# Optimization experiments

Hardware: AMD Instinct MI355X
Metric: run time of the kernel (lower is better)

Reference implementation:

```python
import jax, jax.numpy as jnp
from jax import lax
import numpy as np

D_MODEL = 1024
BATCH = 4
SEQ = 8192
DEPTH = 4

GRID_W = 64
CTX_LEN = 256
N_MIXERS = 4
D_FF = -(-8 * D_MODEL // (3 * 256)) * 256
DEEPNORM_ALPHA = (2 * DEPTH) ** 0.25
DEEPNORM_BETA = (8 * DEPTH) ** -0.25
LN_EPS = 1e-5
RMS_EPS = 1e-6
ROPE_BASE = 10000.0
CHUNK = 64
NEG_INF = -1e30

RET_HEADS = 4
RET_DK = D_MODEL // RET_HEADS
RET_DV = 2 * RET_DK
NA_HEADS = 16
NA_DH = D_MODEL // NA_HEADS
NA_WIN_ROWS = 8
NA_WIN_COLS = 16
NA_QBLOCK_W = 16
NA_BAND_W = NA_QBLOCK_W + NA_WIN_COLS
MLA_HEADS = 16
MLA_NOPE = 64
MLA_ROPE = 32
MLA_V = 64
MLA_Q_LORA = 512
MLA_KV_LORA = 256
MLA_QBLOCK = 128
HG_EXPAND = 128
HG_HEADS = D_MODEL // HG_EXPAND
HG_DI = D_MODEL // HG_HEADS
HG_FDIM = HG_HEADS * HG_EXPAND


def layer_norm(x, g, b):
    xf = x.astype(jnp.float32)
    xc = xf - jnp.mean(xf, -1, keepdims=True)
    var = jnp.mean(xc * xc, -1, keepdims=True)
    return (xc * lax.rsqrt(var + LN_EPS) * g.astype(jnp.float32) + b.astype(jnp.float32)).astype(x.dtype)


def rms_norm(x, g=None):
    xf = x.astype(jnp.float32)
    y = xf * lax.rsqrt(jnp.mean(xf * xf, -1, keepdims=True) + RMS_EPS)
    if g is not None:
        y = y * g.astype(jnp.float32)
    return y.astype(x.dtype)


def modulate(h, shift, scale):
    return h * (1 + scale) + shift


def axial_rope(n_tokens, rot_dim):
    t = jnp.arange(n_tokens)
    rows = (t // GRID_W).astype(jnp.float32)
    cols = (t % GRID_W).astype(jnp.float32)
    n_freq = rot_dim // 4
    inv = ROPE_BASE ** (-jnp.arange(n_freq, dtype=jnp.float32) / n_freq)
    ang = jnp.concatenate([rows[:, None] * inv, cols[:, None] * inv], -1)
    return jnp.cos(ang)[:, None, :], jnp.sin(ang)[:, None, :]


def apply_rope(x, cos, sin):
    x1, x2 = jnp.split(x.astype(jnp.float32), 2, axis=-1)
    return jnp.concatenate([x1 * cos - x2 * sin, x1 * sin + x2 * cos], -1).astype(x.dtype)


def chunk_gla(q, k, v, log_f, s0):
    B, H, L, dk = q.shape
    dv = v.shape[-1]
    n = L // CHUNK

    def to_chunks(a):
        return a.astype(jnp.float32).reshape(B, H, n, CHUNK, a.shape[-1]).transpose(2, 0, 1, 3, 4)

    mask = jnp.tril(jnp.ones((CHUNK, CHUNK), bool))

    def step(S, inp):
        qi, ki, vi, gi = inp
        b = jnp.cumsum(gi, axis=-2)
        b_last = b[..., -1:, :]
        q_d = qi * jnp.exp(b)
        att = jnp.where(mask, jnp.einsum('bhtk,bhsk->bhts', q_d, ki * jnp.exp(-b)), 0.0)
        o = jnp.einsum('bhts,bhsv->bhtv', att, vi) + jnp.einsum('bhtk,bhkv->bhtv', q_d, S)
        S_new = jnp.exp(b_last[..., 0, :])[..., None] * S + jnp.einsum('bhsk,bhsv->bhkv', ki * jnp.exp(b_last - b), vi)
        return S_new, o

    S_fin, oc = lax.scan(step, s0, (to_chunks(q), to_chunks(k), to_chunks(v), to_chunks(log_f)))
    return oc.transpose(1, 2, 0, 3, 4).reshape(B, H, L, dv), S_fin


def bidirectional_scan(ctx_terms, lat_terms):
    qc, kcf, kcb, vc, gcf, gcb = ctx_terms
    ql, klf, klb, vl, glf, glb = lat_terms
    B, H, _, dk = qc.shape
    s0 = jnp.zeros((B, H, dk, vc.shape[-1]), jnp.float32)
    flip = lambda t: jnp.flip(t, axis=2)
    o_cf, s_cf = chunk_gla(qc, kcf, vc, gcf, s0)
    o_cb, s_cb = chunk_gla(flip(qc), flip(kcb), flip(vc), flip(gcb), s0)
    o_lf, _ = chunk_gla(ql, klf, vl, glf, s_cf)
    o_lb, _ = chunk_gla(flip(ql), flip(klb), flip(vl), flip(glb), s_cb)
    return o_cf + flip(o_cb), o_lf + flip(o_lb)


def retention_mixer(a_ctx, a_lat, w_in, decay_param, w_out, want_ctx):
    B, L, _ = a_lat.shape
    hk, hv = RET_HEADS * RET_DK, RET_HEADS * RET_DV
    log_gamma = -jnp.exp(decay_param.astype(jnp.float32))

    def project(a, rope):
        n = a.shape[1]
        q, k, v, g = jnp.split(a @ w_in, [hk, 2 * hk, 2 * hk + hv], axis=-1)
        q = q.reshape(B, n, RET_HEADS, RET_DK)
        k = k.reshape(B, n, RET_HEADS, RET_DK)
        if rope is not None:
            q, k = apply_rope(q, *rope), apply_rope(k, *rope)
        k = k * RET_DK ** -0.5
        v = v.reshape(B, n, RET_HEADS, RET_DV)
        decay = lambda lg: jnp.broadcast_to(lg[None, :, None, None], (B, RET_HEADS, n, RET_DK))
        qh, kh, vh = (t.transpose(0, 2, 1, 3) for t in (q, k, v))
        return (qh, kh, kh, vh, decay(log_gamma[0]), decay(log_gamma[1])), g

    ctx_terms, g_ctx = project(a_ctx, None)
    lat_terms, g_lat = project(a_lat, axial_rope(L, RET_DK))
    o_ctx, o_lat = bidirectional_scan(ctx_terms, lat_terms)

    def readout(o, g):
        n = o.shape[2]
        y = rms_norm(o).transpose(0, 2, 1, 3).reshape(B, n, hv).astype(g.dtype)
        return (jax.nn.silu(g) * y) @ w_out

    return (readout(o_ctx, g_ctx) if want_ctx else None), readout(o_lat, g_lat)


def neighbourhood_mixer(a_ctx, a_lat, w_qkv, rpb, w_out, want_ctx):
    B, L, _ = a_lat.shape
    Lc = a_ctx.shape[1]
    rows = L // GRID_W
    wr = min(NA_WIN_ROWS, rows)
    scale = NA_DH ** -0.5
    q, k, v = jnp.split(a_lat @ w_qkv, 3, axis=-1)
    grid = lambda t: t.reshape(B, rows, GRID_W, NA_HEADS, NA_DH)
    q, k, v = grid(q * scale), grid(k), grid(v)
    qc, kc, vc = (t.reshape(B, Lc, NA_HEADS, NA_DH) for t in jnp.split(a_ctx @ w_qkv, 3, axis=-1))

    n_cb = GRID_W // NA_QBLOCK_W
    band0 = np.clip(np.arange(n_cb) * NA_QBLOCK_W - NA_WIN_COLS // 2, 0, GRID_W - NA_BAND_W)
    kcol = band0[:, None] + np.arange(NA_BAND_W)
    qcol = np.arange(GRID_W).reshape(n_cb, NA_QBLOCK_W)
    wstart = np.clip(qcol - NA_WIN_COLS // 2, 0, GRID_W - NA_WIN_COLS)
    kc3 = kcol[:, None, :]
    col_ok = (kc3 >= wstart[..., None]) & (kc3 < wstart[..., None] + NA_WIN_COLS)
    c_idx = np.clip(kc3 - qcol[..., None] + NA_WIN_COLS - 1, 0, 2 * NA_WIN_COLS - 2)

    def row(r):
        rs = jnp.clip(r - wr // 2, 0, rows - wr)
        qr = lax.dynamic_index_in_dim(q, r, axis=1, keepdims=False).reshape(B, n_cb, NA_QBLOCK_W, NA_HEADS, NA_DH)
        kb = lax.dynamic_slice_in_dim(k, rs, wr, axis=1)[:, :, kcol]
        vb = lax.dynamic_slice_in_dim(v, rs, wr, axis=1)[:, :, kcol]
        r_idx = rs + jnp.arange(wr) - r + NA_WIN_ROWS - 1
        bias = rpb[:, r_idx[None, None, :, None], c_idx[:, :, None, :]]
        s_lat = jnp.einsum('bnqhd,brnkhd->bhnqrk', qr, kb).astype(jnp.float32) + bias[None].astype(jnp.float32)
        s_lat = jnp.where(col_ok[:, :, None, :], s_lat, NEG_INF).reshape(B, NA_HEADS, n_cb, NA_QBLOCK_W, wr * NA_BAND_W)
        s_ctx = jnp.einsum('bnqhd,bchd->bhnqc', qr, kc).astype(jnp.float32)
        p = jax.nn.softmax(jnp.concatenate([s_lat, s_ctx], -1), -1).astype(v.dtype)
        p_lat = p[..., :wr * NA_BAND_W].reshape(B, NA_HEADS, n_cb, NA_QBLOCK_W, wr, NA_BAND_W)
        o = jnp.einsum('bhnqrk,brnkhd->bnqhd', p_lat, vb) + jnp.einsum('bhnqc,bchd->bnqhd', p[..., wr * NA_BAND_W:], vc)
        return o.reshape(B, GRID_W, NA_HEADS * NA_DH)

    o_lat = lax.map(row, jnp.arange(rows)).transpose(1, 0, 2, 3).reshape(B, L, NA_HEADS * NA_DH)
    y_ctx = None
    if want_ctx:
        s = jnp.einsum('bqhd,bkhd->bhqk', qc * scale, kc).astype(jnp.float32)
        p = jax.nn.softmax(s, -1).astype(vc.dtype)
        y_ctx = jnp.einsum('bhqk,bkhd->bqhd', p, vc).reshape(B, Lc, NA_HEADS * NA_DH) @ w_out
    return y_ctx, o_lat @ w_out


def mla_mixer(a_ctx, a_lat, w_down, q_norm, kv_norm, w_uq, w_ukv, w_out, want_ctx):
    B, L, _ = a_lat.shape
    scale = (MLA_NOPE + MLA_ROPE) ** -0.5

    def project(a, rope):
        n = a.shape[1]
        cq, ckv, kr = jnp.split(a @ w_down, [MLA_Q_LORA, MLA_Q_LORA + MLA_KV_LORA], axis=-1)
        q = (rms_norm(cq, q_norm) @ w_uq).reshape(B, n, MLA_HEADS, MLA_NOPE + MLA_ROPE)
        kv = (rms_norm(ckv, kv_norm) @ w_ukv).reshape(B, n, MLA_HEADS, MLA_NOPE + MLA_V)
        q_nope, q_rope = jnp.split(q, [MLA_NOPE], axis=-1)
        k_nope, v = jnp.split(kv, [MLA_NOPE], axis=-1)
        kr = kr[:, :, None, :]
        if rope is not None:
            q_rope, kr = apply_rope(q_rope, *rope), apply_rope(kr, *rope)
        q = jnp.concatenate([q_nope, q_rope], -1) * scale
        k = jnp.concatenate([k_nope, jnp.broadcast_to(kr, (B, n, MLA_HEADS, MLA_ROPE))], -1)
        return q, k, v

    qc, kc, vc = project(a_ctx, None)
    ql, kl, vl = project(a_lat, axial_rope(L, MLA_ROPE))
    k_all = jnp.concatenate([kc, kl], axis=1)
    v_all = jnp.concatenate([vc, vl], axis=1)

    def attend(qb, keys, vals):
        s = jnp.einsum('bqhd,bkhd->bhqk', qb, keys).astype(jnp.float32)
        p = jax.nn.softmax(s, -1).astype(vals.dtype)
        return jnp.einsum('bhqk,bkhd->bqhd', p, vals)

    nb = L // MLA_QBLOCK
    qblocks = ql.reshape(B, nb, MLA_QBLOCK, MLA_HEADS, MLA_NOPE + MLA_ROPE).transpose(1, 0, 2, 3, 4)
    o = lax.map(lambda qb: attend(qb, k_all, v_all), qblocks)
    o_lat = o.transpose(1, 0, 2, 3, 4).reshape(B, L, MLA_HEADS * MLA_V)
    y_ctx = attend(qc, kc, vc).reshape(B, -1, MLA_HEADS * MLA_V) @ w_out if want_ctx else None
    return y_ctx, o_lat @ w_out


def hgrn2_mixer(a_ctx, a_lat, w_in, lower_bounds, norm_g, w_out, layer_idx, want_ctx):
    B = a_lat.shape[0]
    lb_soft = jax.nn.softmax(lower_bounds.astype(jnp.float32), axis=0)
    lb = (jnp.cumsum(lb_soft, axis=0) - lb_soft[0])[layer_idx]

    def project(a):
        n = a.shape[1]
        q, f_f, f_b, i, g = jnp.split(a @ w_in, [HG_FDIM, 2 * HG_FDIM, 3 * HG_FDIM, 3 * HG_FDIM + HG_HEADS * HG_DI], axis=-1)
        heads = lambda t, d: t.reshape(B, n, HG_HEADS, d).transpose(0, 2, 1, 3)
        q = heads(jax.nn.silu(q), HG_EXPAND) * HG_EXPAND ** -0.5

        def gate(f):
            forget = lb + (1 - lb) * jax.nn.sigmoid(f.astype(jnp.float32))
            return heads(1 - forget, HG_EXPAND), heads(jnp.log(forget), HG_EXPAND)

        kf, gf = gate(f_f)
        kb, gb = gate(f_b)
        return (q, kf, kb, heads(i, HG_DI), gf, gb), g
# ... rest of the reference not shown
```

## Files before the change

kernel.hip:

```cpp
#include <hip/hip_runtime.h>
#include <hip/hip_cooperative_groups.h>
#include <cstdio>
#include <cstdint>
namespace cg = cooperative_groups;

#define DI __device__ __forceinline__
DI int tid_() { int t = threadIdx.x; asm volatile("" : "+v"(t)); return t; }
typedef unsigned short bf16_t;
typedef short bf16x8 __attribute__((ext_vector_type(8)));
typedef short s16x4 __attribute__((ext_vector_type(4)));
typedef float f32x4 __attribute__((ext_vector_type(4)));
typedef float f32x16 __attribute__((ext_vector_type(16)));
typedef unsigned u32x4 __attribute__((ext_vector_type(4)));
typedef unsigned u32x2 __attribute__((ext_vector_type(2)));

constexpr int NTHR = 512;
constexpr int T_ALL = 33792, PB = 8448, LC = 256, LL = 8192, DM = 1024, FF = 2816;
constexpr float ALPHA = 1.681792830507429f;
constexpr float LOG2E = 1.4426950408889634f;
constexpr size_t MiB = 1048576;

struct Params {
  const float *x, *c, *ctx, *cctx, *ada_w, *ada_b, *ln_g, *ln_b, *w13, *w2;
  const float *ret_w_in, *ret_decay, *ret_w_out, *na_w_qkv, *na_rpb, *na_w_out;
// ... 49 lines not shown
}
DI int clampi(int v, int lo, int hi) { return v < lo ? lo : (v > hi ? hi : v); }
DI float* hrow(float* hlat, float* hctx, int t) { const int b = t / PB, p = t - b * PB; return p < LC ? hctx + (size_t)(b * LC + p) * DM : hlat + (size_t)(b * LL + p - LC) * DM; }
DI const float* hrowc(const float* hlat, const float* hctx, int t) { const int b = t / PB, p = t - b * PB; return p < LC ? hctx + (size_t)(b * LC + p) * DM : hlat + (size_t)(b * LL + p - LC) * DM; }
DI int modvec(int t) { const int b = t / PB, p = t - b * PB; return p < LC ? 4 : b; }

template <int MODE> DI int srccol(int n) {
  if (MODE == 0) return n;
  if (MODE == 1) { const int c = n >> 5, s = (n >> 4) & 1, i = n & 15; return s * FF + 16 * c + i; }
  if (MODE == 2) { if (n >= 2048) return n; const int w = n & 255, j = w >> 1, s = w & 1; return (n & ~255) + s * 128 + j; }
  if (MODE == 3) { const int h = n / 96, w = n - h * 96; if (w < 64) return n; const int wp = w - 64, j = wp >> 1, s = wp & 1; return h * 96 + 64 + s * 16 + j; }
  if (MODE == 4) { if (n < 1024) return (n >> 6) * 128 + (n & 63); const int m = n - 1024; return (m >> 6) * 128 + 64 + (m & 63); }
  if (MODE == 5) return n < 800 ? n : -1;
  return n;
}
template <int MODE>
DI void convert_w(const float* __restrict__ src, int Nsrc, int K, bf16_t* __restrict__ dst, int Ndst, const float* __restrict__ kscale, float* ldsf) {
  const int tid = threadIdx.x, tn = Ndst / 64, tk = K / 64;
  for (int tile = blockIdx.x; tile < tn * tk; tile += gridDim.x) {
    const int n0 = (tile % tn) * 64, k0 = (tile / tn) * 64;
    __syncthreads();
    for (int e = tid; e < 4096; e += NTHR) {
      const int kk = e >> 6, nn = e & 63, sc = srccol<MODE>(n0 + nn);
      float v = sc >= 0 ? src[(size_t)(k0 + kk) * Nsrc + sc] : 0.f;
      if (kscale) v *= kscale[k0 + kk];
      ldsf[kk * 65 + nn] = v;
    }
    __syncthreads();
    { const int nn = tid >> 3, kc = tid & 7; const float* lp = ldsf + (kc * 8) * 65 + nn;
      u32x4 o; o.x = pk2(lp[0], lp[65]); o.y = pk2(lp[130], lp[195]); o.z = pk2(lp[260], lp[325]); o.w = pk2(lp[390], lp[455]);
      *(u32x4*)(dst + (size_t)(n0 + nn) * K + k0 + kc * 8) = o; }
  }
}

DI void ada_phase(const Params& p, float* ldsf) {
  const int tid = threadIdx.x, lane = tid & 63, w = tid >> 6;
  float* mods = (float*)(p.ws + OFF_MODS);
  __syncthreads();
  for (int e = tid; e < 5120; e += NTHR) { const int mv = e >> 10, k = e & 1023; const float cv = mv < 4 ? p.c[mv * 1024 + k] : p.cctx[k]; ldsf[e] = siluf(cv); }
  __syncthreads();
  float* red = ldsf + 5120;
  for (int item = blockIdx.x; item < 4 * 96; item += gridDim.x) {
// ... 64 lines not shown
#define PG8_LAS __attribute__((address_space(3)))
typedef unsigned short bf16_t;
typedef short bf16x8 __attribute__((ext_vector_type(8)));
typedef float f32x4 __attribute__((ext_vector_type(4)));
typedef unsigned u32x4 __attribute__((ext_vector_type(4)));
constexpr int BM = 256, BK = 64, HALF = 128, HTB = HALF * BK * 2  , STAGE_BYTES = 8 * HTB, NXCD = 8, WGM = 8;

__host__ __device__ __forceinline__ int lds_byte(int r, int c) { const int st = (r >> 4) * 2 + (c >> 5), rr = r & 15, cc = c & 31, ob = rr * 64 + cc * 2; return st * 1024 + (ob ^ (((ob >> 9) & 1) << 5)); }
__host__ __device__ __forceinline__ void stage_rc(int b, int& R, int& C) { const int st = b / 1024, sb = b % 1024, swz = sb ^ (((sb >> 9) & 1) << 5); R = (st >> 1) * 16 + swz / 64; C = (st & 1) * 32 + (swz % 64) / 2; }
__host__ __device__ __forceinline__ int perm32(int rho) { const int n = rho >> 4, i = rho & 15; return 8 * (i >> 2) + 4 * n + (i & 3); }

struct Unit { int pm, pn; };
struct Gemm { const bf16_t* A; const bf16_t* Bt; int M, N, K; };

struct StaticOrder {
    int nM, nN, nwg, G, c;
    __host__ __device__ void init(int M, int N, int G_, int c_) { nM = M / BM; nN = N / BM; nwg = nM * nN; G = G_; c = c_; }
    __host__ __device__ bool next(int i, Unit& u) const {
        const long L = (long)i * G + c; if (L >= nwg) return false;
        int wgid = (int)L; { const int q = nwg / NXCD, r = nwg % NXCD, xcd = wgid % NXCD, off = wgid / NXCD; wgid = (xcd < r ? xcd * (q + 1) : r * (q + 1) + (xcd - r) * q) + off; }
        const int nig = WGM * nN, gid = wgid / nig, fm = gid * WGM, gsz = (nM - fm) < WGM ? (nM - fm) : WGM;
        u.pm = fm + ((wgid % nig) % gsz); u.pn = (wgid % nig) / gsz; return true;
    }
    __device__ __forceinline__ void a_ready(const Unit&) const {}
    __device__ __forceinline__ void done(const Unit&) const {}
};
template <class Epi, class Sched, bool ALIGN_EPI = false, bool SP2 = false>
__device__ __forceinline__ void gemm_phase(PG8_LAS unsigned char* lds, const Gemm g, const Sched& S, const Epi& E) {
    const int tid = tid_(), wid = __builtin_amdgcn_readfirstlane(tid >> 6), lane = tid & 63, wr = wid >> 2, wc = wid & 3, fr = lane & 15, fq = lane >> 4;
    const int K = g.K, nt = K / BK;
    unsigned voffA[2], voffB[2];
#pragma unroll
    for (int i = 0; i < 2; ++i) { int R, C; stage_rc(tid * 16 + i * 8192, R, C); const int Rb = Epi::PERM ? ((R & ~31) + perm32(R & 31)) : R;
        voffA[i] = (unsigned)(R * K + C) * 2u; voffB[i] = (unsigned)(Rb * K + C) * 2u; }
    const size_t kstep = (size_t)(BK * 2);
    const size_t hstep = (size_t)HALF * K * 2;
    const size_t tstep = 2 * hstep;
// ... 107 lines not shown
}

template <class E4> struct EpiWrap { static constexpr bool PERM = false, AFTER_DRAIN = false; E4 e;
  DI void operator()(const f32x4 (&acc)[2][2][4][2], const pg8::Unit& u, int wr, int wc, int fr, int fq) const {
#pragma unroll
    for (int ai = 0; ai < 2; ++ai)
#pragma unroll
      for (int m = 0; m < 4; ++m) { const int row = u.pm * 256 + ai * 128 + wr * 64 + m * 16 + fr;
#pragma unroll
        for (int bj = 0; bj < 2; ++bj) { const int col = u.pn * 256 + bj * 128 + wc * 32 + 4 * fq;
          if constexpr (E4::PAIR) e.pair(row, ((col - 4 * fq) >> 1) + 4 * fq, acc[ai][bj][m][0], acc[ai][bj][m][1]);
          else { e(row, col, acc[ai][bj][m][0]); e(row, col + 16, acc[ai][bj][m][1]); } }
        asm volatile("" ::: "memory"); }
  } };
template <class E4>
DI void big_gemm(const bf16_t* A, const bf16_t* W, int M, int N, int K, const E4& e4, char* lds) {
  __syncthreads();
  pg8::Gemm g{A, W, M, N, K}; pg8::StaticOrder S; S.init(M, N, (int)gridDim.x, (int)blockIdx.x); EpiWrap<E4> E{e4};
  pg8::gemm_phase<EpiWrap<E4>, pg8::StaticOrder, true, true>((PG8_LAS unsigned char*)lds, g, S, E);
  __syncthreads();
}
struct GemmArgs { const bf16_t* A; int lda; const bf16_t* W; int ldw; int M, N, K; };
constexpr int LDT = 72;
template <bool TRANS, class Epi>
DI void gemm_phase(const GemmArgs g, const Epi epi, char* lds) {
  const int tid = threadIdx.x, lane = tid & 63, w = tid >> 6, wm = w & 3, wn = w >> 2, g4 = lane >> 4, l16 = lane & 15;
  const int nN = g.N / 128, ntiles = (g.M / 256) * nN, nk = g.K / 64;
  bf16_t* As = (bf16_t*)lds; bf16_t* Bs = As + 256 * LDT;
  for (int tile = blockIdx.x; tile < ntiles; tile += gridDim.x) {
    const int pm = tile / nN, pn = tile - pm * nN;
    const bf16_t* Ag = g.A + (size_t)(pm * 256) * g.lda; const bf16_t* Wg = g.W + (size_t)(pn * 128) * g.ldw;
    f32x4 acc[4][4];
#pragma unroll
// ... 121 lines not shown
    float mrow = -1e30f, lsum = 0.f;
    auto qk = [&](int buf, f32x16 (&s)[2]) { const bf16_t* Kc = Ks + buf * KB;
#pragma unroll
      for (int j = 0; j < 2; ++j) {
#pragma unroll
        for (int i = 0; i < 16; ++i) s[j][i] = 0.f;
#pragma unroll
        for (int ks = 0; ks < 6; ++ks) { const bf16x8 kf = *(const bf16x8*)(Kc + (32 * j + c) * KLD + ks * 16 + hh * 8); s[j] = mfma32(kf, qf[ks], s[j]); }
      } };
    auto smpv = [&](int buf, f32x16 (&s)[2]) { const bf16_t* Vc = Vs + buf * VB;
      float mx = s[0][0];
#pragma unroll
      for (int j = 0; j < 2; ++j)
#pragma unroll
        for (int i = 0; i < 16; ++i) mx = fmaxf(mx, s[j][i]);
      mx = fmaxf(mx, __shfl_xor(mx, 32));
      const float mnew = fmaxf(mrow, mx), alpha = __builtin_amdgcn_exp2f(mrow - mnew); mrow = mnew;
      float ps = 0.f;
#pragma unroll
      for (int j = 0; j < 2; ++j)
#pragma unroll
        for (int i = 0; i < 16; ++i) { s[j][i] = __builtin_amdgcn_exp2f(s[j][i] - mnew); ps += s[j][i]; }
      lsum = lsum * alpha + ps;
#pragma unroll
      for (int i = 0; i < 16; ++i) { oacc[0][i] *= alpha; oacc[1][i] *= alpha; }
#pragma unroll
      for (int j = 0; j < 2; ++j)
#pragma unroll
        for (int sx = 0; sx < 2; ++sx) {
          const bf16x8 pf = pack8(s[j][8 * sx], s[j][8 * sx + 1], s[j][8 * sx + 2], s[j][8 * sx + 3], s[j][8 * sx + 4], s[j][8 * sx + 5], s[j][8 * sx + 6], s[j][8 * sx + 7]);
#pragma unroll
          for (int dt = 0; dt < 2; ++dt) { const bf16_t* vp = Vc + (32 * dt + c) * VLD + 32 * j + 16 * sx + 4 * hh;
            const bf16x8 vf = cat44(*(const s16x4*)vp, *(const s16x4*)(vp + 8)); oacc[dt] = mfma32(vf, pf, oacc[dt]); }
        } };
    __syncthreads();
    gload(0); lstore(0); gload(1); lstore(1); if (nkt > 2) gload(2);
    __syncthreads();
    f32x16 sA[2], sB[2];
    qk(0, sA);
    int b0 = 0, b1 = 1, b2 = 2;
// ... 6 lines not shown
      if (kt + 3 < nkt) { lstore(b0); if (kt + 4 < nkt) gload(kt + 4); }
      if (kt + 2 < nkt) qk(b2, sA);
      smpv(b1, sB);
      { const int t0 = b0; b0 = b2; b2 = b1; b1 = t0; }
    }
    lsum += __shfl_xor(lsum, 32); const float inv = 1.f / lsum;
    bf16_t* op = o + (tokbase + qbase + w * 32 + c) * 1024 + h * 64 + 4 * hh;
#pragma unroll
    for (int dt = 0; dt < 2; ++dt)
#pragma unroll
      for (int rg = 0; rg < 4; ++rg) st4bf(op + 32 * dt + 8 * rg, (f32x4){oacc[dt][4 * rg] * inv, oacc[dt][4 * rg + 1] * inv, oacc[dt][4 * rg + 2] * inv, oacc[dt][4 * rg + 3] * inv});
  }
}

constexpr int NKC = 72, NVC = 264;
template <bool CTX>
DI void na_wave(const bf16_t* __restrict__ Q, const bf16_t* __restrict__ K, const bf16_t* __restrict__ vT, bf16_t* __restrict__ o, const float* rpb  ,
                const bf16_t* Kc, const bf16_t* Vc  , int b, int h, int r, int n, int lane) {
  constexpr int NT = CTX ? 16 : 32;
  const int g = lane >> 4, l16 = lane & 15; const size_t tokbase = (size_t)b * PB;
  const int qpos = CTX ? (n * 16 + l16) : (LC + r * 64 + n * 16 + l16);
  const int rs = clampi(r - 4, 0, 120), band0 = clampi(16 * n - 8, 0, 32);
  const bf16_t* qp = Q + (tokbase + qpos) * 1024 + h * 64 + g * 8;
  const bf16x8 q0 = *(const bf16x8*)qp, q1 = *(const bf16x8*)(qp + 32);
  f32x4 S[NT];
#pragma unroll
  for (int kt = 0; kt < NT; ++kt) {
    f32x4 s;
    if (!CTX && kt < 16) {
      const int kpos = LC + (rs + (kt >> 1)) * 64 + band0 + 16 * (kt & 1) + l16;
      const bf16_t* kp = K + (tokbase + kpos) * 1024 + h * 64 + g * 8;
      s = mfma16(*(const bf16x8*)kp, q0, (f32x4){0.f, 0.f, 0.f, 0.f}); s = mfma16(*(const bf16x8*)(kp + 32), q1, s);
      const int qcol = 16 * n + l16, wstart = clampi(qcol - 8, 0, 48); const float* bp = rpb + (rs + (kt >> 1) - r + 7) * 31;
#pragma unroll
      for (int rr = 0; rr < 4; ++rr) { const int kcol = band0 + 16 * (kt & 1) + 4 * g + rr; const bool ok = kcol >= wstart && kcol < wstart + 16;
        s[rr] = ok ? (s[rr] + bp[clampi(kcol - qcol + 15, 0, 30)]) * LOG2E : -1e30f; }
    } else {
      const bf16_t* kp = Kc + (16 * (CTX ? kt : kt - 16) + l16) * NKC + g * 8;
      s = mfma16(*(const bf16x8*)kp, q0, (f32x4){0.f, 0.f, 0.f, 0.f}); s = mfma16(*(const bf16x8*)(kp + 32), q1, s);
      s = s * LOG2E;
    }
    S[kt] = s;
    if ((kt & 3) == 3) asm volatile("" ::: "memory");
  }
  float mx = S[0][0];
#pragma unroll
  for (int kt = 0; kt < NT; ++kt) mx = fmaxf(fmaxf(fmaxf(mx, S[kt][0]), fmaxf(S[kt][1], S[kt][2])), S[kt][3]);
  mx = fmaxf(mx, __shfl_xor(mx, 16)); mx = fmaxf(mx, __shfl_xor(mx, 32));
  float ls = 0.f;
#pragma unroll
  for (int kt = 0; kt < NT; ++kt)
#pragma unroll
    for (int rr = 0; rr < 4; ++rr) { S[kt][rr] = __builtin_amdgcn_exp2f(S[kt][rr] - mx); ls += S[kt][rr]; }
  ls += __shfl_xor(ls, 16); ls += __shfl_xor(ls, 32);
  f32x4 O[4];
#pragma unroll
  for (int dt = 0; dt < 4; ++dt) O[dt] = (f32x4){0.f, 0.f, 0.f, 0.f};
  const bf16_t* vb = vT + ((size_t)(b * 16 + h) * 64 + l16) * PB;
#pragma unroll
  for (int kk = 0; kk < NT / 2; ++kk) {
    const bf16x8 pf = pack8(S[2 * kk][0], S[2 * kk][1], S[2 * kk][2], S[2 * kk][3], S[2 * kk + 1][0], S[2 * kk + 1][1], S[2 * kk + 1][2], S[2 * kk + 1][3]);
    if (!CTX && kk < 8) {
      const int pos0 = LC + (rs + kk) * 64 + band0 + 4 * g;
#pragma unroll
      for (int dt = 0; dt < 4; ++dt) { const bf16_t* vp = vb + (size_t)(dt * 16) * PB + pos0; const bf16x8 vf = cat44(*(const s16x4*)vp, *(const s16x4*)(vp + 16)); O[dt] = mfma16(vf, pf, O[dt]); }
    } else {
      const int pos0 = 32 * (CTX ? kk : kk - 8) + 4 * g;
#pragma unroll
      for (int dt = 0; dt < 4; ++dt) { const bf16_t* vp = Vc + (dt * 16 + l16) * NVC + pos0; const bf16x8 vf = cat44(*(const s16x4*)vp, *(const s16x4*)(vp + 16)); O[dt] = mfma16(vf, pf, O[dt]); }
    }
    if ((kk & 1) == 1) asm volatile("" ::: "memory");
  }
  const float inv = 1.f / ls; bf16_t* op = o + (tokbase + qpos) * 1024 + h * 64 + 4 * g;
#pragma unroll
  for (int dt = 0; dt < 4; ++dt) st4bf(op + 16 * dt, O[dt] * inv);
}
DI void na_attn_phase(const Params& p, char* lds) {
  const bf16_t* Q = (const bf16_t*)(p.ws + N_Q); const bf16_t* K = (const bf16_t*)(p.ws + N_K); const bf16_t* vT = (const bf16_t*)(p.ws + N_VT); bf16_t* o = (bf16_t*)(p.ws + OFF_A);
  bf16_t* Kc = (bf16_t*)lds; bf16_t* Vc = Kc + 256 * NKC; float* rl = (float*)(Vc + 64 * NVC);
  const int tid = threadIdx.x, lane = tid & 63, w = tid >> 6;
  for (int item = blockIdx.x; item < 256; item += gridDim.x) {
    const int qtr = item & 3, h = (item >> 2) & 15, b = item >> 6; const size_t tokbase = (size_t)b * PB;
    __syncthreads();
#pragma unroll
    for (int i = 0; i < 4; ++i) { const int e = tid + NTHR * i; const int key = e >> 3, kc = e & 7; *(u32x4*)(Kc + key * NKC + kc * 8) = *(const u32x4*)(K + (tokbase + key) * 1024 + h * 64 + kc * 8); }
#pragma unroll
    for (int i = 0; i < 4; ++i) { const int e = tid + NTHR * i; const int d = e >> 5, pc = e & 31; *(u32x4*)(Vc + d * NVC + pc * 8) = *(const u32x4*)(vT + ((size_t)(b * 16 + h) * 64 + d) * PB + pc * 8); }
    for (int e = tid; e < 465; e += NTHR) rl[e] = p.na_rpb[h * 465 + e];
    __syncthreads();
#pragma unroll 1
    for (int j = 0; j < 16; ++j) { const int qi = j * 8 + w; int ln = lane; asm volatile("" : "+v"(ln)); na_wave<false>(Q, K, vT, o, rl, Kc, Vc, b, h, qtr * 32 + (qi >> 2), qi & 3, ln); }
    if (w < 4) na_wave<true>(Q, K, vT, o, rl, Kc, Vc, b, h, 0, qtr * 4 + w, lane);
  }
}

template <int DK> struct ScanLds { static constexpr int QLD = DK + 8, TLD = 72;
  static constexpr int OFF_QD = 0, OFF_KD = OFF_QD + 64 * QLD * 2, OFF_VT = OFF_KD + 64 * QLD * 2, OFF_ATT = OFF_VT + 64 * TLD * 2, OFF_ST = OFF_ATT + 64 * TLD * 2, OFF_EB = OFF_ST + 64 * QLD * 2, OFF_QS = OFF_EB + DK * 4, TOTAL = OFF_QS + 8 * DK * 4; };
DI int scan_pos(int dir, int i, int tl) { if (dir == 0) return i * 64 + tl; return i < 4 ? 255 - (i * 64 + tl) : 8447 - ((i - 4) * 64 + tl); }
DI bf16x8 gather8(const bf16_t* p, int stride) {
  const unsigned a0 = p[0], a1 = p[stride], a2 = p[2 * stride], a3 = p[3 * stride], a4 = p[4 * stride], a5 = p[5 * stride], a6 = p[6 * stride], a7 = p[7 * stride];
  u32x4 r; r.x = a0 | (a1 << 16); r.y = a2 | (a3 << 16); r.z = a4 | (a5 << 16); r.w = a6 | (a7 << 16); return __builtin_bit_cast(bf16x8, r);
}

template <int DK, bool HG>
DI void scan_phase(const Params& p, char* lds) {
  typedef ScanLds<DK> L;
  bf16_t* Qd = (bf16_t*)(lds + L::OFF_QD); bf16_t* Kd = (bf16_t*)(lds + L::OFF_KD); bf16_t* Vt = (bf16_t*)(lds + L::OFF_VT);
// ... 196 lines not shown
            const unsigned tg = og / nx;
            if (og + 1u == (tg + 1u) * nx) xb_add(&bar[XB_TOPGEN], 1u);
            else XB_SPIN(xb_ld(&bar[XB_TOPGEN]) == tg, bar);
            __builtin_amdgcn_fence(__ATOMIC_ACQUIRE, "agent");
            xb_add(&bar[XB_XGEN(b.x)], 1u);
            asm volatile("s_waitcnt vmcnt(0)" ::: "memory");
        } else {
            XB_SPIN(xb_ld(&bar[XB_XGEN(b.x)]) == gen, bar);
            __builtin_amdgcn_fence(__ATOMIC_ACQUIRE, "agent");
            asm volatile("s_waitcnt vmcnt(0)" ::: "memory");
        }
    }
    __syncthreads();
}

constexpr int LDS_BYTES = ScanLds<256>::TOTAL > pg8::STAGE_BYTES ? ScanLds<256>::TOTAL : pg8::STAGE_BYTES;
static_assert(LDS_BYTES <= 163840, "LDS");
static_assert(LDS_BYTES >= (256 + 128) * LDT * 2 && LDS_BYTES >= 3 * 64 * (KLD + VLD) * 2 && LDS_BYTES >= (5120 + 8 * 5 * 64) * 4, "LDS phases");

DI void ffn_and_ln(const Params& p, const XcdBarrier& xb, char* lds, int layer, const bf16_t* w13, const bf16_t* w2) {
  const float* mods = (const float*)(p.ws + OFF_MODS); float* hctx = (float*)(p.ws + OFF_HCTX); bf16_t* a = (bf16_t*)(p.ws + OFF_A); bf16_t* U = (bf16_t*)(p.ws + F_U);
  { EpiSwiglu e{U}; big_gemm(a, w13, T_ALL, 5632, 1024, e, lds); }
  xcd_barrier(xb);
  { EpiResid e{p.out, hctx, p.out, hctx, mods + (size_t)layer * 5 * 6144 + 5 * 1024, (const float2*)(p.ws + OFF_LNS), p.ln_g + (size_t)(layer * 2) * 1024, p.ln_b + (size_t)(layer * 2) * 1024}; big_gemm(U, w2, T_ALL, 1024, FF, e, lds); }
  xcd_barrier(xb);
  ln_phase(p, layer, 1, layer < 3 ? layer + 1 : 3, 0, layer == 3);
  xcd_barrier(xb);
}

__global__ void __launch_bounds__(NTHR) mega(Params p) {
  __shared__ __attribute__((aligned(16))) char lds[LDS_BYTES];
  cg::grid_group grid = cg::this_grid();
  __shared__ uint4 xb_words;
  if (threadIdx.x == 0) xb_words = make_uint4(0u, 0u, 0u, 0u);
  __syncthreads();
  const XcdBarrier xb = xcd_barrier_post((unsigned*)(p.ws + OFF_BAR), (volatile LAS unsigned*)&xb_words);
  float* ldsf = (float*)lds;
  const float* mods = (const float*)(p.ws + OFF_MODS); float* hctx = (float*)(p.ws + OFF_HCTX); bf16_t* a = (bf16_t*)(p.ws + OFF_A);
  const float2* tabR = (const float2*)(p.ws + OFF_TABR); const float2* tabM = (const float2*)(p.ws + OFF_TABM); float* rs = (float*)(p.ws + OFF_RS);
// ... 59 lines not shown
    xcd_barrier(xb);
    mla_attn_phase(p, lds);
    xcd_barrier(xb);
    { EpiResid e{p.out, hctx, p.out, hctx, mods + (size_t)2 * 5 * 6144 + 2 * 1024, (const float2*)(p.ws + OFF_LNS), p.ln_g + (size_t)(1 * 2 + 1) * 1024, p.ln_b + (size_t)(1 * 2 + 1) * 1024}; big_gemm(a, (const bf16_t*)(p.ws + W2_OUT), T_ALL, 1024, 1024, e, lds); }
    xcd_barrier(xb);
    ln_phase(p, 2, 0, 2, 3, false);
    xcd_barrier(xb);
    ffn_and_ln(p, xb, lds, 2, (const bf16_t*)(p.ws + W2_W13), (const bf16_t*)(p.ws + W2_W2));
  }
  { { EpiHg e{(bf16_t*)(p.ws + H_P)}; big_gemm(a, (const bf16_t*)(p.ws + W3_IN), T_ALL, 5120, 1024, e, lds); }
    xcd_barrier(xb);
    scan_phase<128, true>(p, lds);
    xcd_barrier(xb);
    hg_readout_phase(p);
    xcd_barrier(xb);
    { EpiResid e{p.out, hctx, p.out, hctx, mods + (size_t)3 * 5 * 6144 + 2 * 1024, (const float2*)(p.ws + OFF_LNS), p.ln_g + (size_t)(2 * 2 + 1) * 1024, p.ln_b + (size_t)(2 * 2 + 1) * 1024}; big_gemm(a, (const bf16_t*)(p.ws + W3_OUT), T_ALL, 1024, 1024, e, lds); }
    xcd_barrier(xb);
    ln_phase(p, 3, 0, 3, 3, false);
    xcd_barrier(xb);
    ffn_and_ln(p, xb, lds, 3, (const bf16_t*)(p.ws + W3_W13), (const bf16_t*)(p.ws + W3_W2));
  }
}

extern "C" void kernel_launch(void* const* d_in, const int* in_sizes, int n_in, void* d_out, int out_size, void* d_ws, size_t ws_size, hipStream_t stream) {
  static int grid_blocks = 0;
  if (!grid_blocks) {
    int dev = 0, cus = 0, per_cu = 0;
    (void)hipGetDevice(&dev);
    (void)hipDeviceGetAttribute(&cus, hipDeviceAttributeMultiprocessorCount, dev);
    (void)hipOccupancyMaxActiveBlocksPerMultiprocessor(&per_cu, mega, NTHR, 0);
    if (per_cu != 1) per_cu = 1;
// ... 13 lines not shown
```

Baseline: 9.408 ms.

## Stage NA key/value windows in LDS, skip ctx rows in last layer, lazy softmax rescale

Several independent changes land together. Neighbourhood attention now stages each row-pair's key and value windows in LDS, so the waves sharing them stop issuing redundant global loads, and the context queries move into a separate simplified wave. The final layer's FFN and output GEMMs only schedule the latent M-tiles, skipping context rows whose results are never read. The MLA online softmax rescales only when the running max grows by more than a threshold, and weight conversion uses vectorised 4-wide loads. The extra LDS window and added barriers raise LDS use, and the lazy rescale trades exactness of the max for fewer multiplies.

```diff
diff --git a/kernel.hip b/kernel.hip
--- a/kernel.hip
+++ b/kernel.hip
@@ -87,18 +87,23 @@
   if (MODE == 5) return n < 800 ? n : -1;
   return n;
 }
+template <int MODE> DI f32x4 cvt_load4(const float* __restrict__ row, int n) {
+  if (MODE == 2 && n < 2048) { const int w = n & 255, j = w >> 1; const float* b = row + (n & ~255) + j; const f32x2 lo = *(const f32x2*)b, hi = *(const f32x2*)(b + 128); return (f32x4){lo[0], hi[0], lo[1], hi[1]}; }
+  if (MODE == 3) { return (f32x4){row[srccol<3>(n)], row[srccol<3>(n + 1)], row[srccol<3>(n + 2)], row[srccol<3>(n + 3)]}; }
+  const int sc = srccol<MODE>(n); if (sc < 0) return (f32x4){0.f, 0.f, 0.f, 0.f};
+  return *(const f32x4*)(row + sc);
+}
 template <int MODE>
 DI void convert_w(const float* __restrict__ src, int Nsrc, int K, bf16_t* __restrict__ dst, int Ndst, const float* __restrict__ kscale, float* ldsf) {
   const int tid = threadIdx.x, tn = Ndst / 64, tk = K / 64;
   for (int tile = blockIdx.x; tile < tn * tk; tile += gridDim.x) {
     const int n0 = (tile % tn) * 64, k0 = (tile / tn) * 64;
     __syncthreads();
-    for (int e = tid; e < 4096; e += NTHR) {
-      const int kk = e >> 6, nn = e & 63, sc = srccol<MODE>(n0 + nn);
-      float v = sc >= 0 ? src[(size_t)(k0 + kk) * Nsrc + sc] : 0.f;
-      if (kscale) v *= kscale[k0 + kk];
-      ldsf[kk * 65 + nn] = v;
-    }
+#pragma unroll
+    for (int i = 0; i < 2; ++i) { const int kk = (tid >> 4) + 32 * i, nn = (tid & 15) * 4;
+      f32x4 v = cvt_load4<MODE>(src + (size_t)(k0 + kk) * Nsrc, n0 + nn);
+      if (kscale) v = v * kscale[k0 + kk];
+      float* lp = ldsf + kk * 65 + nn; lp[0] = v[0]; lp[1] = v[1]; lp[2] = v[2]; lp[3] = v[3]; }
     __syncthreads();
     { const int nn = tid >> 3, kc = tid & 7; const float* lp = ldsf + (kc * 8) * 65 + nn;
       u32x4 o; o.x = pk2(lp[0], lp[65]); o.y = pk2(lp[130], lp[195]); o.z = pk2(lp[260], lp[325]); o.w = pk2(lp[390], lp[455]);
@@ -193,13 +198,13 @@
 struct Gemm { const bf16_t* A; const bf16_t* Bt; int M, N, K; };
 
 struct StaticOrder {
-    int nM, nN, nwg, G, c;
-    __host__ __device__ void init(int M, int N, int G_, int c_) { nM = M / BM; nN = N / BM; nwg = nM * nN; G = G_; c = c_; }
+    int nM, nN, nwg, G, c, lat;
+    __host__ __device__ void init(int M, int N, int G_, int c_, int lat_ = 0) { lat = lat_; nM = lat ? 128 : M / BM; nN = N / BM; nwg = nM * nN; G = G_; c = c_; }
     __host__ __device__ bool next(int i, Unit& u) const {
         const long L = (long)i * G + c; if (L >= nwg) return false;
         int wgid = (int)L; { const int q = nwg / NXCD, r = nwg % NXCD, xcd = wgid % NXCD, off = wgid / NXCD; wgid = (xcd < r ? xcd * (q + 1) : r * (q + 1) + (xcd - r) * q) + off; }
         const int nig = WGM * nN, gid = wgid / nig, fm = gid * WGM, gsz = (nM - fm) < WGM ? (nM - fm) : WGM;
-        u.pm = fm + ((wgid % nig) % gsz); u.pn = (wgid % nig) / gsz; return true;
+        u.pm = fm + ((wgid % nig) % gsz); u.pn = (wgid % nig) / gsz; if (lat) u.pm += (u.pm >> 5) + 1; return true;
     }
     __device__ __forceinline__ void a_ready(const Unit&) const {}
     __device__ __forceinline__ void done(const Unit&) const {}
@@ -337,9 +342,9 @@
         asm volatile("" ::: "memory"); }
   } };
 template <class E4>
-DI void big_gemm(const bf16_t* A, const bf16_t* W, int M, int N, int K, const E4& e4, char* lds) {
+DI void big_gemm(const bf16_t* A, const bf16_t* W, int M, int N, int K, const E4& e4, char* lds, int lat_only = 0) {
   __syncthreads();
-  pg8::Gemm g{A, W, M, N, K}; pg8::StaticOrder S; S.init(M, N, (int)gridDim.x, (int)blockIdx.x); EpiWrap<E4> E{e4};
+  pg8::Gemm g{A, W, M, N, K}; pg8::StaticOrder S; S.init(M, N, (int)gridDim.x, (int)blockIdx.x, lat_only); EpiWrap<E4> E{e4};
   pg8::gemm_phase<EpiWrap<E4>, pg8::StaticOrder, true, true>((PG8_LAS unsigned char*)lds, g, S, E);
   __syncthreads();
 }
@@ -491,16 +496,19 @@
       for (int j = 0; j < 2; ++j)
 #pragma unroll
         for (int i = 0; i < 16; ++i) mx = fmaxf(mx, s[j][i]);
-      mx = fmaxf(mx, __shfl_xor(mx, 32));
-      const float mnew = fmaxf(mrow, mx), alpha = __builtin_amdgcn_exp2f(mrow - mnew); mrow = mnew;
-      float ps = 0.f;
+      if (__builtin_amdgcn_ballot_w64(mx > mrow + 8.f) != 0ull) {
+        mx = fmaxf(mx, __shfl_xor(mx, 32));
+        const float mnew = fmaxf(mrow, mx), alpha = __builtin_amdgcn_exp2f(mrow - mnew); mrow = mnew;
+        lsum *= alpha;
+#pragma unroll
+        for (int i = 0; i < 16; ++i) { oacc[0][i] *= alpha; oacc[1][i] *= alpha; }
+      }
+      float ps0 = 0.f, ps1 = 0.f;
 #pragma unroll
       for (int j = 0; j < 2; ++j)
 #pragma unroll
-        for (int i = 0; i < 16; ++i) { s[j][i] = __builtin_amdgcn_exp2f(s[j][i] - mnew); ps += s[j][i]; }
-      lsum = lsum * alpha + ps;
-#pragma unroll
-      for (int i = 0; i < 16; ++i) { oacc[0][i] *= alpha; oacc[1][i] *= alpha; }
+        for (int i = 0; i < 16; i += 2) { s[j][i] = __builtin_amdgcn_exp2f(s[j][i] - mrow); ps0 += s[j][i]; s[j][i + 1] = __builtin_amdgcn_exp2f(s[j][i + 1] - mrow); ps1 += s[j][i + 1]; }
+      lsum += ps0 + ps1;
 #pragma unroll
       for (int j = 0; j < 2; ++j)
 #pragma unroll
@@ -537,62 +545,35 @@
 }
 
 constexpr int NKC = 72, NVC = 264;
-template <bool CTX>
-DI void na_wave(const bf16_t* __restrict__ Q, const bf16_t* __restrict__ K, const bf16_t* __restrict__ vT, bf16_t* __restrict__ o, const float* rpb  ,
-                const bf16_t* Kc, const bf16_t* Vc  , int b, int h, int r, int n, int lane) {
-  constexpr int NT = CTX ? 16 : 32;
-  const int g = lane >> 4, l16 = lane & 15; const size_t tokbase = (size_t)b * PB;
-  const int qpos = CTX ? (n * 16 + l16) : (LC + r * 64 + n * 16 + l16);
-  const int rs = clampi(r - 4, 0, 120), band0 = clampi(16 * n - 8, 0, 32);
+constexpr int NWK = 72, NWV = 584;
+constexpr int NA_OFF_VC = 256 * NKC * 2, NA_OFF_RPB = NA_OFF_VC + 64 * NVC * 2, NA_OFF_W = NA_OFF_RPB + 1920, NA_LDS = NA_OFF_W + 576 * NWK * 2;
+static_assert(64 * NWV * 2 <= 576 * NWK * 2 && NA_OFF_W % 16 == 0, "NA window");
+DI void na_ctx_wave(const bf16_t* __restrict__ Q, bf16_t* __restrict__ o, const bf16_t* Kc, const bf16_t* Vc, int b, int h, int qb, int lane) {
+  const int g = lane >> 4, l16 = lane & 15; const size_t tokbase = (size_t)b * PB; const int qpos = qb * 16 + l16;
   const bf16_t* qp = Q + (tokbase + qpos) * 1024 + h * 64 + g * 8;
   const bf16x8 q0 = *(const bf16x8*)qp, q1 = *(const bf16x8*)(qp + 32);
-  f32x4 S[NT];
-#pragma unroll
-  for (int kt = 0; kt < NT; ++kt) {
-    f32x4 s;
-    if (!CTX && kt < 16) {
-      const int kpos = LC + (rs + (kt >> 1)) * 64 + band0 + 16 * (kt & 1) + l16;
-      const bf16_t* kp = K + (tokbase + kpos) * 1024 + h * 64 + g * 8;
-      s = mfma16(*(const bf16x8*)kp, q0, (f32x4){0.f, 0.f, 0.f, 0.f}); s = mfma16(*(const bf16x8*)(kp + 32), q1, s);
-      const int qcol = 16 * n + l16, wstart = clampi(qcol - 8, 0, 48); const float* bp = rpb + (rs + (kt >> 1) - r + 7) * 31;
-#pragma unroll
-      for (int rr = 0; rr < 4; ++rr) { const int kcol = band0 + 16 * (kt & 1) + 4 * g + rr; const bool ok = kcol >= wstart && kcol < wstart + 16;
-        s[rr] = ok ? (s[rr] + bp[clampi(kcol - qcol + 15, 0, 30)]) * LOG2E : -1e30f; }
-    } else {
-      const bf16_t* kp = Kc + (16 * (CTX ? kt : kt - 16) + l16) * NKC + g * 8;
-      s = mfma16(*(const bf16x8*)kp, q0, (f32x4){0.f, 0.f, 0.f, 0.f}); s = mfma16(*(const bf16x8*)(kp + 32), q1, s);
-      s = s * LOG2E;
-    }
-    S[kt] = s;
-    if ((kt & 3) == 3) asm volatile("" ::: "memory");
-  }
+  f32x4 S[16];
+#pragma unroll
+  for (int kt = 0; kt < 16; ++kt) { const bf16_t* kp = Kc + (16 * kt + l16) * NKC + g * 8;
+    f32x4 s = mfma16(*(const bf16x8*)kp, q0, (f32x4){0.f, 0.f, 0.f, 0.f}); s = mfma16(*(const bf16x8*)(kp + 32), q1, s); S[kt] = s * LOG2E; }
   float mx = S[0][0];
 #pragma unroll
-  for (int kt = 0; kt < NT; ++kt) mx = fmaxf(fmaxf(fmaxf(mx, S[kt][0]), fmaxf(S[kt][1], S[kt][2])), S[kt][3]);
+  for (int kt = 0; kt < 16; ++kt) mx = fmaxf(fmaxf(fmaxf(mx, S[kt][0]), fmaxf(S[kt][1], S[kt][2])), S[kt][3]);
   mx = fmaxf(mx, __shfl_xor(mx, 16)); mx = fmaxf(mx, __shfl_xor(mx, 32));
   float ls = 0.f;
 #pragma unroll
-  for (int kt = 0; kt < NT; ++kt)
+  for (int kt = 0; kt < 16; ++kt)
 #pragma unroll
     for (int rr = 0; rr < 4; ++rr) { S[kt][rr] = __builtin_amdgcn_exp2f(S[kt][rr] - mx); ls += S[kt][rr]; }
   ls += __shfl_xor(ls, 16); ls += __shfl_xor(ls, 32);
   f32x4 O[4];
 #pragma unroll
   for (int dt = 0; dt < 4; ++dt) O[dt] = (f32x4){0.f, 0.f, 0.f, 0.f};
-  const bf16_t* vb = vT + ((size_t)(b * 16 + h) * 64 + l16) * PB;
-#pragma unroll
-  for (int kk = 0; kk < NT / 2; ++kk) {
+#pragma unroll
+  for (int kk = 0; kk < 8; ++kk) {
     const bf16x8 pf = pack8(S[2 * kk][0], S[2 * kk][1], S[2 * kk][2], S[2 * kk][3], S[2 * kk + 1][0], S[2 * kk + 1][1], S[2 * kk + 1][2], S[2 * kk + 1][3]);
-    if (!CTX && kk < 8) {
-      const int pos0 = LC + (rs + kk) * 64 + band0 + 4 * g;
-#pragma unroll
-      for (int dt = 0; dt < 4; ++dt) { const bf16_t* vp = vb + (size_t)(dt * 16) * PB + pos0; const bf16x8 vf = cat44(*(const s16x4*)vp, *(const s16x4*)(vp + 16)); O[dt] = mfma16(vf, pf, O[dt]); }
-    } else {
-      const int pos0 = 32 * (CTX ? kk : kk - 8) + 4 * g;
-#pragma unroll
-      for (int dt = 0; dt < 4; ++dt) { const bf16_t* vp = Vc + (dt * 16 + l16) * NVC + pos0; const bf16x8 vf = cat44(*(const s16x4*)vp, *(const s16x4*)(vp + 16)); O[dt] = mfma16(vf, pf, O[dt]); }
-    }
-    if ((kk & 1) == 1) asm volatile("" ::: "memory");
+#pragma unroll
+    for (int dt = 0; dt < 4; ++dt) { const bf16_t* vp = Vc + (dt * 16 + l16) * NVC + 32 * kk + 4 * g; const bf16x8 vf = cat44(*(const s16x4*)vp, *(const s16x4*)(vp + 16)); O[dt] = mfma16(vf, pf, O[dt]); }
   }
   const float inv = 1.f / ls; bf16_t* op = o + (tokbase + qpos) * 1024 + h * 64 + 4 * g;
 #pragma unroll
@@ -600,20 +581,88 @@
 }
 DI void na_attn_phase(const Params& p, char* lds) {
   const bf16_t* Q = (const bf16_t*)(p.ws + N_Q); const bf16_t* K = (const bf16_t*)(p.ws + N_K); const bf16_t* vT = (const bf16_t*)(p.ws + N_VT); bf16_t* o = (bf16_t*)(p.ws + OFF_A);
-  bf16_t* Kc = (bf16_t*)lds; bf16_t* Vc = Kc + 256 * NKC; float* rl = (float*)(Vc + 64 * NVC);
-  const int tid = threadIdx.x, lane = tid & 63, w = tid >> 6;
+  bf16_t* Kc = (bf16_t*)lds; bf16_t* Vc = (bf16_t*)(lds + NA_OFF_VC); float* rl = (float*)(lds + NA_OFF_RPB); bf16_t* W = (bf16_t*)(lds + NA_OFF_W);
+  const int tid = threadIdx.x, lane = tid & 63, w = tid >> 6, g = lane >> 4, l16 = lane & 15;
   for (int item = blockIdx.x; item < 256; item += gridDim.x) {
     const int qtr = item & 3, h = (item >> 2) & 15, b = item >> 6; const size_t tokbase = (size_t)b * PB;
+    const bf16_t* kbase = K + (tokbase + LC) * 1024 + h * 64; const bf16_t* vbase = vT + (size_t)(b * 16 + h) * 64 * PB + LC;
     __syncthreads();
 #pragma unroll
     for (int i = 0; i < 4; ++i) { const int e = tid + NTHR * i; const int key = e >> 3, kc = e & 7; *(u32x4*)(Kc + key * NKC + kc * 8) = *(const u32x4*)(K + (tokbase + key) * 1024 + h * 64 + kc * 8); }
 #pragma unroll
     for (int i = 0; i < 4; ++i) { const int e = tid + NTHR * i; const int d = e >> 5, pc = e & 31; *(u32x4*)(Vc + d * NVC + pc * 8) = *(const u32x4*)(vT + ((size_t)(b * 16 + h) * 64 + d) * PB + pc * 8); }
     for (int e = tid; e < 465; e += NTHR) rl[e] = p.na_rpb[h * 465 + e];
-    __syncthreads();
+    u32x4 rw[9];
 #pragma unroll 1
-    for (int j = 0; j < 16; ++j) { const int qi = j * 8 + w; int ln = lane; asm volatile("" : "+v"(ln)); na_wave<false>(Q, K, vT, o, rl, Kc, Vc, b, h, qtr * 32 + (qi >> 2), qi & 3, ln); }
-    if (w < 4) na_wave<true>(Q, K, vT, o, rl, Kc, Vc, b, h, 0, qtr * 4 + w, lane);
+    for (int j = 0; j < 16; ++j) {
+      int ln = lane, tt = tid; asm volatile("" : "+v"(ln), "+v"(tt)); const int gg = ln >> 4, ll = ln & 15;
+      const int r0 = qtr * 32 + 2 * j, rs0 = clampi(r0 - 4, 0, 120), r = r0 + (w >> 2), n = w & 3, rs = clampi(r - 4, 0, 120), dr = rs - rs0, band0 = clampi(16 * n - 8, 0, 32);
+      const int qpos = LC + r * 64 + n * 16 + ll;
+#pragma unroll
+      for (int i = 0; i < 9; ++i) { const int e = tt + NTHR * i; rw[i] = *(const u32x4*)(kbase + (size_t)(rs0 * 64 + (e >> 3)) * 1024 + (e & 7) * 8); }
+      __syncthreads();
+#pragma unroll
+      for (int i = 0; i < 9; ++i) { const int e = tt + NTHR * i; *(u32x4*)(W + (e >> 3) * NWK + (e & 7) * 8) = rw[i]; }
+      __syncthreads();
+      const bf16_t* qp = Q + (tokbase + qpos) * 1024 + h * 64 + gg * 8;
+      const bf16x8 q0 = *(const bf16x8*)qp, q1 = *(const bf16x8*)(qp + 32);
+      f32x4 S[32];
+#pragma unroll
+      for (int kt = 0; kt < 32; ++kt) {
+        f32x4 s;
+        if (kt < 16) {
+          const bf16_t* kp = W + ((dr + (kt >> 1)) * 64 + band0 + 16 * (kt & 1) + ll) * NWK + gg * 8;
+          s = mfma16(*(const bf16x8*)kp, q0, (f32x4){0.f, 0.f, 0.f, 0.f}); s = mfma16(*(const bf16x8*)(kp + 32), q1, s);
+          const int qcol = 16 * n + ll, wstart = clampi(qcol - 8, 0, 48); const float* bp = rl + (rs + (kt >> 1) - r + 7) * 31;
+#pragma unroll
+          for (int rr = 0; rr < 4; ++rr) { const int kcol = band0 + 16 * (kt & 1) + 4 * gg + rr; const bool ok = kcol >= wstart && kcol < wstart + 16;
+            s[rr] = ok ? (s[rr] + bp[clampi(kcol - qcol + 15, 0, 30)]) * LOG2E : -1e30f; }
+        } else {
+          const bf16_t* kp = Kc + (16 * (kt - 16) + ll) * NKC + gg * 8;
+          s = mfma16(*(const bf16x8*)kp, q0, (f32x4){0.f, 0.f, 0.f, 0.f}); s = mfma16(*(const bf16x8*)(kp + 32), q1, s);
+          s = s * LOG2E;
+        }
+        S[kt] = s;
+        if ((kt & 7) == 7) asm volatile("" ::: "memory");
+      }
+      float mx = S[0][0];
+#pragma unroll
+      for (int kt = 0; kt < 32; ++kt) mx = fmaxf(fmaxf(fmaxf(mx, S[kt][0]), fmaxf(S[kt][1], S[kt][2])), S[kt][3]);
+      mx = fmaxf(mx, __shfl_xor(mx, 16)); mx = fmaxf(mx, __shfl_xor(mx, 32));
+      float ls = 0.f;
+#pragma unroll
+      for (int kt = 0; kt < 32; ++kt)
+#pragma unroll
+        for (int rr = 0; rr < 4; ++rr) { S[kt][rr] = __builtin_amdgcn_exp2f(S[kt][rr] - mx); ls += S[kt][rr]; }
+      ls += __shfl_xor(ls, 16); ls += __shfl_xor(ls, 32);
+      bf16x8 pf[16];
+#pragma unroll
+      for (int kk = 0; kk < 16; ++kk) pf[kk] = pack8(S[2 * kk][0], S[2 * kk][1], S[2 * kk][2], S[2 * kk][3], S[2 * kk + 1][0], S[2 * kk + 1][1], S[2 * kk + 1][2], S[2 * kk + 1][3]);
+#pragma unroll
+      for (int i = 0; i < 9; ++i) { const int e = tt + NTHR * i, d = e / 72, pc = e - d * 72; rw[i] = *(const u32x4*)(vbase + (size_t)d * PB + rs0 * 64 + pc * 8); }
+      __syncthreads();
+#pragma unroll
+      for (int i = 0; i < 9; ++i) { const int e = tt + NTHR * i, d = e / 72, pc = e - d * 72; *(u32x4*)(W + d * NWV + pc * 8) = rw[i]; }
+      __syncthreads();
+      f32x4 O[4];
+#pragma unroll
+      for (int dt = 0; dt < 4; ++dt) O[dt] = (f32x4){0.f, 0.f, 0.f, 0.f};
+#pragma unroll
+      for (int kk = 0; kk < 16; ++kk) {
+        if (kk < 8) {
+#pragma unroll
+          for (int dt = 0; dt < 4; ++dt) { const bf16_t* vp = W + (dt * 16 + ll) * NWV + (dr + kk) * 64 + band0 + 4 * gg; const bf16x8 vf = cat44(*(const s16x4*)vp, *(const s16x4*)(vp + 16)); O[dt] = mfma16(vf, pf[kk], O[dt]); }
+        } else {
+#pragma unroll
+          for (int dt = 0; dt < 4; ++dt) { const bf16_t* vp = Vc + (dt * 16 + ll) * NVC + 32 * (kk - 8) + 4 * gg; const bf16x8 vf = cat44(*(const s16x4*)vp, *(const s16x4*)(vp + 16)); O[dt] = mfma16(vf, pf[kk], O[dt]); }
+        }
+        if ((kk & 3) == 3) asm volatile("" ::: "memory");
+      }
+      const float inv = 1.f / ls; bf16_t* op = o + (tokbase + qpos) * 1024 + h * 64 + 4 * gg;
+#pragma unroll
+      for (int dt = 0; dt < 4; ++dt) st4bf(op + 16 * dt, O[dt] * inv);
+    }
+    if (w < 4) na_ctx_wave(Q, o, Kc, Vc, b, h, qtr * 4 + w, lane);
   }
 }
 
@@ -840,15 +889,16 @@
     __syncthreads();
 }
 
-constexpr int LDS_BYTES = ScanLds<256>::TOTAL > pg8::STAGE_BYTES ? ScanLds<256>::TOTAL : pg8::STAGE_BYTES;
+constexpr int LDS_BYTES0 = ScanLds<256>::TOTAL > pg8::STAGE_BYTES ? ScanLds<256>::TOTAL : pg8::STAGE_BYTES;
+constexpr int LDS_BYTES = LDS_BYTES0 > NA_LDS ? LDS_BYTES0 : NA_LDS;
 static_assert(LDS_BYTES <= 163840, "LDS");
 static_assert(LDS_BYTES >= (256 + 128) * LDT * 2 && LDS_BYTES >= 3 * 64 * (KLD + VLD) * 2 && LDS_BYTES >= (5120 + 8 * 5 * 64) * 4, "LDS phases");
 
 DI void ffn_and_ln(const Params& p, const XcdBarrier& xb, char* lds, int layer, const bf16_t* w13, const bf16_t* w2) {
   const float* mods = (const float*)(p.ws + OFF_MODS); float* hctx = (float*)(p.ws + OFF_HCTX); bf16_t* a = (bf16_t*)(p.ws + OFF_A); bf16_t* U = (bf16_t*)(p.ws + F_U);
-  { EpiSwiglu e{U}; big_gemm(a, w13, T_ALL, 5632, 1024, e, lds); }
+  { EpiSwiglu e{U}; big_gemm(a, w13, T_ALL, 5632, 1024, e, lds, layer == 3); }
   xcd_barrier(xb);
-  { EpiResid e{p.out, hctx, p.out, hctx, mods + (size_t)layer * 5 * 6144 + 5 * 1024, (const float2*)(p.ws + OFF_LNS), p.ln_g + (size_t)(layer * 2) * 1024, p.ln_b + (size_t)(layer * 2) * 1024}; big_gemm(U, w2, T_ALL, 1024, FF, e, lds); }
+  { EpiResid e{p.out, hctx, p.out, hctx, mods + (size_t)layer * 5 * 6144 + 5 * 1024, (const float2*)(p.ws + OFF_LNS), p.ln_g + (size_t)(layer * 2) * 1024, p.ln_b + (size_t)(layer * 2) * 1024}; big_gemm(U, w2, T_ALL, 1024, FF, e, lds, layer == 3); }
   xcd_barrier(xb);
   ln_phase(p, layer, 1, layer < 3 ? layer + 1 : 3, 0, layer == 3);
   xcd_barrier(xb);
@@ -938,7 +988,7 @@
     xcd_barrier(xb);
     hg_readout_phase(p);
     xcd_barrier(xb);
-    { EpiResid e{p.out, hctx, p.out, hctx, mods + (size_t)3 * 5 * 6144 + 2 * 1024, (const float2*)(p.ws + OFF_LNS), p.ln_g + (size_t)(2 * 2 + 1) * 1024, p.ln_b + (size_t)(2 * 2 + 1) * 1024}; big_gemm(a, (const bf16_t*)(p.ws + W3_OUT), T_ALL, 1024, 1024, e, lds); }
+    { EpiResid e{p.out, hctx, p.out, hctx, mods + (size_t)3 * 5 * 6144 + 2 * 1024, (const float2*)(p.ws + OFF_LNS), p.ln_g + (size_t)(2 * 2 + 1) * 1024, p.ln_b + (size_t)(2 * 2 + 1) * 1024}; big_gemm(a, (const bf16_t*)(p.ws + W3_OUT), T_ALL, 1024, 1024, e, lds, 1); }
     xcd_barrier(xb);
     ln_phase(p, 3, 0, 3, 3, false);
     xcd_barrier(xb);
```

Result: faster. 8.992 ms (-4.4%).
